# Kernel tuning notes

Measured on AMD Instinct MI355X. Metric: run time of the kernel, lower is better.

Reference implementation:

```python
"""Two-layer chunk-causal hybrid encoder trunk.

Even layers: one combined input projection feeding two parallel head groups,
  (A) chunked gMLP spatial gating (4 groups, 128-position blocks, block-lower-triangular
      chunk mask) and (B) Conformer convolution module (GLU -> causal depthwise conv(31)
      -> LayerNorm -> swish). Outputs are concatenated into one output projection.
Odd layers: S5-style block-diagonal complex state-space layer (groups of 16 channels,
  64-dim complex diagonal state per group, ZOH, associative scan) -> GELU -> GLU output
  projection.
Every layer then cross-attends (4 heads) into the memory tokens and runs a SwiGLU FFN.
Pre-RMSNorm on every sub-layer, plain residual adds, final RMSNorm.

Inputs:  x (BATCH, SEQ, D_MODEL), mem (BATCH, MEM_LEN, D_MODEL), plus parameters.
Output:  (BATCH, SEQ, D_MODEL).
"""
import math
import jax, jax.numpy as jnp
from jax import lax

D_MODEL = 1024
BATCH = 8
SEQ = 4096
DEPTH = 2

CHUNK = 64
MEM_LEN = 256
EPS = 1e-6
A_WIDTH = 512
A_GROUPS = 4
A_GROUP_DIM = A_WIDTH // A_GROUPS
GMLP_BLOCK = 128
B_WIDTH = 512
CONV_WIDTH = 31
MIX_WIDTH = A_WIDTH + B_WIDTH
IN_WIDTH = 2 * A_WIDTH + 2 * B_WIDTH
C_WIDTH = 512
C_GROUP_CH = 16
C_GROUPS = C_WIDTH // C_GROUP_CH
C_STATE = 64
DT_MIN = 1e-3
DT_MAX = 1e-1
CA_HEADS = 4
CA_HEAD_DIM = D_MODEL // CA_HEADS
FFN_HIDDEN = -(-8 * D_MODEL // (3 * 256)) * 256
N_EVEN = (DEPTH + 1) // 2
N_ODD = DEPTH // 2


def rmsnorm(x, g):
    xf = x.astype(jnp.float32)
    y = xf * lax.rsqrt(jnp.mean(xf * xf, axis=-1, keepdims=True) + EPS)
    return (y * g.astype(jnp.float32)).astype(x.dtype)


def layernorm(x, g=None, b=None):
    xf = x.astype(jnp.float32)
    mu = jnp.mean(xf, axis=-1, keepdims=True)
    xc = xf - mu
    y = xc * lax.rsqrt(jnp.mean(xc * xc, axis=-1, keepdims=True) + EPS)
    if g is not None:
        y = y * g.astype(jnp.float32) + b.astype(jnp.float32)
    return y.astype(x.dtype)


def gmlp_spatial_gate(u, v, w_s, b_s):
    bn, s, _ = v.shape
    v = layernorm(v)
    v = v.reshape(bn, s // GMLP_BLOCK, GMLP_BLOCK, A_GROUPS, A_GROUP_DIM)
    chunk_id = jnp.arange(GMLP_BLOCK) // CHUNK
    mask = chunk_id[None, :] <= chunk_id[:, None]
    w = jnp.where(mask[None], w_s, jnp.zeros_like(w_s))
    sg = jnp.einsum('gij,bnjgc->bnigc', w, v) + b_s.T[None, None, :, :, None]
    return u * sg.reshape(bn, s, A_WIDTH)


def conformer_conv(a, g, conv_w, conv_b, ln_g, ln_b):
    h = a * jax.nn.sigmoid(g)
    h = lax.conv_general_dilated(
        h, conv_w[:, None, :].astype(h.dtype), window_strides=(1,),
        padding=[(CONV_WIDTH - 1, 0)], dimension_numbers=('NWC', 'WIO', 'NWC'),
        feature_group_count=B_WIDTH) + conv_b
    h = layernorm(h, ln_g, ln_b)
    return jax.nn.silu(h)


def _complex_affine_combine(e1, e2):
    a1r, a1i, b1r, b1i = e1
    a2r, a2i, b2r, b2i = e2
    ar = a1r * a2r - a1i * a2i
    ai = a1r * a2i + a1i * a2r
    br = a2r * b1r - a2i * b1i + b2r
    bi = a2r * b1i + a2i * b1r + b2i
    return (ar, ai, br, bi)


def s5_layer(u, lam_re, lam_im, log_dt, b_re, b_im, c_re, c_im, d_skip):
    bn, s, _ = u.shape
    f32 = jnp.float32
    uf = u.astype(f32)
    dt = jnp.exp(log_dt.astype(f32))[:, None]
    lr = lam_re.astype(f32)
    li = lam_im.astype(f32)
    mag = jnp.exp(lr * dt)
    ar = mag * jnp.cos(li * dt)
    ai = mag * jnp.sin(li * dt)
    den = lr * lr + li * li
    qr = ((ar - 1.0) * lr + ai * li) / den
    qi = (ai * lr - (ar - 1.0) * li) / den
    br_ = b_re.astype(f32)
    bi_ = b_im.astype(f32)
    bbr = qr[..., None] * br_ - qi[..., None] * bi_
    bbi = qr[..., None] * bi_ + qi[..., None] * br_
    ug = uf.reshape(bn, s, C_GROUPS, C_GROUP_CH).transpose(1, 0, 2, 3)
    bu_r = jnp.einsum('sbgc,gpc->sbgp', ug, bbr)
    bu_i = jnp.einsum('sbgc,gpc->sbgp', ug, bbi)
    a_r = jnp.broadcast_to(ar[None, None], (s, 1, C_GROUPS, C_STATE))
    a_i = jnp.broadcast_to(ai[None, None], (s, 1, C_GROUPS, C_STATE))
    _, _, xr, xi = lax.associative_scan(_complex_affine_combine, (a_r, a_i, bu_r, bu_i), axis=0)
    y = (jnp.einsum('sbgp,gcp->sbgc', xr, c_re.astype(f32))
         - jnp.einsum('sbgp,gcp->sbgc', xi, c_im.astype(f32)))
    y = y.transpose(1, 0, 2, 3).reshape(bn, s, C_WIDTH) + d_skip.astype(f32) * uf
    return y.astype(u.dtype)


def cross_attention(xn, memn, wq, wk, wv, wo):
    bn, s, _ = xn.shape
    m = memn.shape[1]
    q = (xn @ wq).reshape(bn, s, CA_HEADS, CA_HEAD_DIM)
    k = (memn @ wk).reshape(bn, m, CA_HEADS, CA_HEAD_DIM)
    v = (memn @ wv).reshape(bn, m, CA_HEADS, CA_HEAD_DIM)
    sc = jnp.einsum('bshd,bmhd->bhsm', q, k).astype(jnp.float32) * (CA_HEAD_DIM ** -0.5)
    p = jax.nn.softmax(sc, axis=-1).astype(v.dtype)
    o = jnp.einsum('bhsm,bmhd->bshd', p, v).reshape(bn, s, D_MODEL)
    return o @ wo


def swiglu(xn, wg, wu, wd):
    return (jax.nn.silu(xn @ wg) * (xn @ wu)) @ wd


def setup_inputs(seed: int = 0) -> dict:
    key = jax.random.key(seed)
    ks = iter(jax.random.split(key, 48))

    def nrm(shape, scale):
        return jax.random.normal(next(ks), shape, jnp.float32) * scale

    def gain(shape):
        return 1.0 + nrm(shape, 0.02)

    d, h = D_MODEL, FFN_HIDDEN
    inp = {}
    inp['x'] = nrm((BATCH, SEQ, d), 1.0)
    inp['mem'] = nrm((BATCH, MEM_LEN, d), 1.0)
    inp['e_norm'] = gain((N_EVEN, d))
    inp['e_w_in'] = nrm((N_EVEN, d, IN_WIDTH), d ** -0.5)
    inp['e_gmlp_w'] = nrm((N_EVEN, A_GROUPS, GMLP_BLOCK, GMLP_BLOCK), 0.5 * GMLP_BLOCK ** -0.5)
    inp['e_gmlp_b'] = gain((N_EVEN, A_GROUPS, GMLP_BLOCK))
    inp['e_conv_w'] = nrm((N_EVEN, CONV_WIDTH, B_WIDTH), CONV_WIDTH ** -0.5)
    inp['e_conv_b'] = nrm((N_EVEN, B_WIDTH), 0.02)
    inp['e_conv_ln_g'] = gain((N_EVEN, B_WIDTH))
    inp['e_conv_ln_b'] = nrm((N_EVEN, B_WIDTH), 0.02)
    inp['e_w_out'] = nrm((N_EVEN, MIX_WIDTH, d), MIX_WIDTH ** -0.5)
    inp['o_norm'] = gain((N_ODD, d))
    inp['o_w_in'] = nrm((N_ODD, d, C_WIDTH), d ** -0.5)
    inp['o_lam_re'] = -0.5 + nrm((N_ODD, C_GROUPS, C_STATE), 0.01)
    inp['o_lam_im'] = (math.pi * jnp.arange(C_STATE, dtype=jnp.float32))[None, None, :] + nrm((N_ODD, C_GROUPS, C_STATE), 0.01)
    inp['o_log_dt'] = jax.random.uniform(next(ks), (N_ODD, C_GROUPS), jnp.float32, math.log(DT_MIN), math.log(DT_MAX))
    inp['o_b_re'] = nrm((N_ODD, C_GROUPS, C_STATE, C_GROUP_CH), (2 * C_GROUP_CH) ** -0.5)
    inp['o_b_im'] = nrm((N_ODD, C_GROUPS, C_STATE, C_GROUP_CH), (2 * C_GROUP_CH) ** -0.5)
    inp['o_c_re'] = nrm((N_ODD, C_GROUPS, C_GROUP_CH, C_STATE), (2 * C_STATE) ** -0.5)
    inp['o_c_im'] = nrm((N_ODD, C_GROUPS, C_GROUP_CH, C_STATE), (2 * C_STATE) ** -0.5)
    inp['o_d'] = gain((N_ODD, C_WIDTH))
    inp['o_w_out'] = nrm((N_ODD, C_WIDTH, 2 * d), C_WIDTH ** -0.5)
    inp['ca_norm'] = gain((DEPTH, d))
    inp['ca_mem_norm'] = gain((DEPTH, d))
    inp['ca_wq'] = nrm((DEPTH, d, d), d ** -0.5)
    inp['ca_wk'] = nrm((DEPTH, d, d), d ** -0.5)
    inp['ca_wv'] = nrm((DEPTH, d, d), d ** -0.5)
    inp['ca_wo'] = nrm((DEPTH, d, d), d ** -0.5)
    inp['ffn_norm'] = gain((DEPTH, d))
    inp['ffn_w_gate'] = nrm((DEPTH, d, h), d ** -0.5)
    inp['ffn_w_up'] = nrm((DEPTH, d, h), d ** -0.5)
    inp['ffn_w_down'] = nrm((DEPTH, h, d), h ** -0.5)
    inp['final_norm'] = gain((d,))
    return inp


def reference(x, mem, e_norm, e_w_in, e_gmlp_w, e_gmlp_b, e_conv_w, e_conv_b, e_conv_ln_g,
              e_conv_ln_b, e_w_out, o_norm, o_w_in, o_lam_re, o_lam_im, o_log_dt, o_b_re,
              o_b_im, o_c_re, o_c_im, o_d, o_w_out, ca_norm, ca_mem_norm, ca_wq, ca_wk, ca_wv,
              ca_wo, ffn_norm, ffn_w_gate, ffn_w_up, ffn_w_down, final_norm):
    for i in range(DEPTH):
        j = i // 2
        if i % 2 == 0:
            hn = rmsnorm(x, e_norm[j])
            proj = hn @ e_w_in[j]
            a_u, a_v, b_a, b_g = jnp.split(proj, [A_WIDTH, 2 * A_WIDTH, 2 * A_WIDTH + B_WIDTH], axis=-1)
            out_a = gmlp_spatial_gate(jax.nn.gelu(a_u), jax.nn.gelu(a_v), e_gmlp_w[j], e_gmlp_b[j])
            out_b = conformer_conv(b_a, b_g, e_conv_w[j], e_conv_b[j], e_conv_ln_g[j], e_conv_ln_b[j])
            mix = jnp.concatenate([out_a, out_b], axis=-1) @ e_w_out[j]
        else:
            hn = rmsnorm(x, o_norm[j])
            u = hn @ o_w_in[j]
            y = s5_layer(u, o_lam_re[j], o_lam_im[j], o_log_dt[j], o_b_re[j], o_b_im[j],
                         o_c_re[j], o_c_im[j], o_d[j])
            o = jax.nn.gelu(y) @ o_w_out[j]
            mix = o[..., :D_MODEL] * jax.nn.sigmoid(o[..., D_MODEL:])
        x = x + mix
        x = x + cross_attention(rmsnorm(x, ca_norm[i]), rmsnorm(mem, ca_mem_norm[i]),
                                ca_wq[i], ca_wk[i], ca_wv[i], ca_wo[i])
        x = x + swiglu(rmsnorm(x, ffn_norm[i]), ffn_w_gate[i], ffn_w_up[i], ffn_w_down[i])
    return rmsnorm(x, final_norm)
```

## Files before the change

### kernel.hip

```cpp
#include <hip/hip_runtime.h>
#include <hip/hip_cooperative_groups.h>
#include <cstdio>
#include <cstdint>
namespace cg = cooperative_groups;

#ifndef MK_MULTI
#define MK_MULTI 0
#endif
#ifndef MK_ALIGN
#define MK_ALIGN true
#endif
#ifndef MK_CGSYNC
#define MK_CGSYNC 0
#endif

#define LAS __attribute__((address_space(3)))
typedef unsigned short bf16_t;
typedef short bf16x8 __attribute__((ext_vector_type(8)));
typedef float f32x4 __attribute__((ext_vector_type(4)));
typedef float f32x2 __attribute__((ext_vector_type(2)));
typedef unsigned u32x4 __attribute__((ext_vector_type(4)));
typedef unsigned u32x2 __attribute__((ext_vector_type(2)));

constexpr int T = 32768, D = 1024, SEQ = 4096, NB = 8, MT = 2048, FH = 2816;
constexpr float EPS = 1e-6f;
constexpr int SL = 32;
constexpr int NCH = T / SL;
constexpr int AK = SL * 16 + 128;

constexpr size_t MiB = 1u << 20;
constexpr size_t WS_WIN0 = 0, WS_WOUT0 = 4 * MiB, WS_WOIN = 6 * MiB, WS_WOOUT = 7 * MiB, WS_WQ = 9 * MiB, WS_WK = 13 * MiB, WS_WV = 17 * MiB, WS_WO = 21 * MiB;
constexpr size_t WS_WGU = 25 * MiB, WS_WD = 47 * MiB, WS_GW = 58 * MiB, WS_AL = 59 * MiB, WS_BT3 = 60 * MiB, WS_GM = 80 * MiB, WS_MEMN = 88 * MiB, WS_KL = 92 * MiB, WS_VL = 100 * MiB;
constexpr size_t WS_XB = 110 * MiB, WS_QO = 174 * MiB, WS_P = 238 * MiB, WS_R0 = 302 * MiB;
constexpr size_t WS_WQK = WS_P, WS_WVO = WS_P + 32 * MiB;
constexpr size_t WS_HM = WS_R0, WS_U = WS_R0, WS_V = WS_R0 + 32 * MiB, WS_H = WS_R0 + 64 * MiB, WS_MIX = WS_R0 + 96 * MiB;
constexpr size_t WS_ACOMB = WS_R0, WS_XLOC = WS_R0 + 40 * MiB, WS_Y = WS_R0 + 56 * MiB;
constexpr size_t WS_SS = WS_R0 + 176 * MiB, WS_VST = WS_SS + 2 * MiB, WS_BAR = WS_VST + 1 * MiB, WS_END = WS_BAR + 1 * MiB;
constexpr size_t WGU_L = (size_t)2 * FH * D * 2, WD_L = (size_t)D * FH * 2, WSQ_L = (size_t)D * D * 2;

constexpr int RING_BYTES = 131072, XCH_OFF = RING_BYTES, MISC_OFF = RING_BYTES + 8192, LDS_BYTES = 147456;

__device__ __forceinline__ unsigned cvt_pk_bf16(float lo, float hi) { unsigned r; asm volatile("v_cvt_pk_bf16_f32 %0, %1, %2" : "=v"(r) : "v"(lo), "v"(hi)); return r; }
__device__ __forceinline__ float bf2f(unsigned short b) { return __builtin_bit_cast(float, (unsigned)b << 16); }
__device__ __forceinline__ float bflo(unsigned w) { return __builtin_bit_cast(float, w << 16); }
__device__ __forceinline__ float bfhi(unsigned w) { return __builtin_bit_cast(float, w & 0xffff0000u); }
__device__ __forceinline__ float sigmoid_f(float x) { return __builtin_amdgcn_rcpf(1.0f + __expf(-x)); }
__device__ __forceinline__ float silu_f(float x) { return x * sigmoid_f(x); }
__device__ __forceinline__ float gelu_f(float x) { return x * sigmoid_f(1.5957691216f * (x + 0.044715f * x * x * x)); }
typedef unsigned long long u64;
__device__ __forceinline__ void fx_add(u64* p, float q) { atomicAdd(p, (u64)(long long)(q * 16777216.0f)); }
__device__ __forceinline__ float fx_get(const u64* p) { return (float)(long long)(*p) * (1.0f / 16777216.0f); }
__device__ __forceinline__ float wave_sum(float v) {
#pragma unroll
    for (int o = 1; o < 64; o <<= 1) v += __shfl_xor(v, o);
    return v;
}
__device__ __forceinline__ u32x4 pack8(f32x4 a, f32x4 b) { u32x4 w; w.x = cvt_pk_bf16(a[0], a[1]); w.y = cvt_pk_bf16(a[2], a[3]); w.z = cvt_pk_bf16(b[0], b[1]); w.w = cvt_pk_bf16(b[2], b[3]); return w; }

namespace pg8 {
constexpr int BM = 256, BK = 64, HALF = 128, HTB = HALF * BK * 2, NXCD = 8, WGM = 8;
__device__ __forceinline__ int lds_byte(int r, int c) { const int st = (r >> 4) * 2 + (c >> 5), rr = r & 15, cc = c & 31, ob = rr * 64 + cc * 2; return st * 1024 + (ob ^ (((ob >> 9) & 1) << 5)); }
__device__ __forceinline__ void stage_rc(int b, int& R, int& C) { const int st = b / 1024, sb = b % 1024, swz = sb ^ (((sb >> 9) & 1) << 5); R = (st >> 1) * 16 + swz / 64; C = (st & 1) * 32 + (swz % 64) / 2; }
__device__ __forceinline__ int perm32(int rho) { const int n = rho >> 4, i = rho & 15; return 8 * (i >> 2) + 4 * n + (i & 3); }
// ... 288 lines not shown
__device__ __forceinline__ unsigned xb_ld(unsigned* p)              { return __hip_atomic_load(p, __ATOMIC_RELAXED, __HIP_MEMORY_SCOPE_AGENT); }
__device__ __forceinline__ unsigned xb_add(unsigned* p, unsigned v) { return __hip_atomic_fetch_add(p, v, __ATOMIC_RELAXED, __HIP_MEMORY_SCOPE_AGENT); }
__device__ __forceinline__ unsigned xb_xcc_id() { return (unsigned)__builtin_amdgcn_s_getreg((3 << 11) | 20) & 0xFu; }
#define XB_SPIN(cond, bar) do { unsigned _sp = 0; while (cond) { __builtin_amdgcn_s_sleep(1); \
    if ((++_sp & 255u) == 0u) { if (xb_ld(&(bar)[XB_TMO])) break; if (_sp > XB_SPIN_CAP) { atomicAdd(&(bar)[XB_TMO], 1u); break; } } } } while (0)
struct XcdBarrier { unsigned* bar; unsigned x; volatile LAS unsigned* st; };
__device__ __forceinline__ XcdBarrier xcd_barrier_post(unsigned* bar, volatile LAS unsigned* st) {
    XcdBarrier b; b.bar = bar; b.x = xb_xcc_id(); b.st = st;
    if (threadIdx.x == 0) (void)xb_add(&bar[XB_XCNT(b.x)], 1u);
    return b;
}
__device__ __forceinline__ void xcd_barrier_complete(unsigned* bar, unsigned x, unsigned& nloc, unsigned& nx) {
    const unsigned G = gridDim.x * gridDim.y * gridDim.z;
    unsigned sum, cnt, mine, sp = 0u;
    for (;;) {
        sum = 0u; cnt = 0u; mine = 0u;
#pragma unroll
        for (unsigned j = 0; j < 16; ++j) { const unsigned c = xb_ld(&bar[XB_XCNT(j)]); sum += c; cnt += (c > 0u) ? 1u : 0u; mine = (j == x) ? c : mine; }
        if (sum == G) break;
        __builtin_amdgcn_s_sleep(1);
        if ((++sp & 255u) == 0u) { if (xb_ld(&bar[XB_TMO])) break; if (sp > XB_SPIN_CAP) { atomicAdd(&bar[XB_TMO], 1u); break; } }
    }
    nloc = mine > 0u ? mine : 1u; nx = cnt > 0u ? cnt : 1u;
}
__device__ __forceinline__ void xcd_barrier(const XcdBarrier& b) {
    asm volatile("s_waitcnt vmcnt(0)" ::: "memory");
    __syncthreads();
    if (threadIdx.x == 0) {
        unsigned* bar = b.bar;
        __builtin_amdgcn_s_waitcnt(0);
        unsigned nloc = b.st[0], nx = b.st[1];
        if (nloc == 0u) { xcd_barrier_complete(bar, b.x, nloc, nx); b.st[0] = nloc; b.st[1] = nx; }
        const unsigned old = xb_add(&bar[XB_XSUB(b.x)], 1u);
        const unsigned gen = old / nloc;
        if (old + 1u == (gen + 1u) * nloc) {
            __builtin_amdgcn_fence(__ATOMIC_RELEASE, "agent");
            asm volatile("s_waitcnt vmcnt(0)" ::: "memory");
            const unsigned og = xb_add(&bar[XB_TOP], 1u);
            const unsigned tg = og / nx;
            if (og + 1u == (tg + 1u) * nx) xb_add(&bar[XB_TOPGEN], 1u);
            else XB_SPIN(xb_ld(&bar[XB_TOPGEN]) == tg, bar);
            __builtin_amdgcn_fence(__ATOMIC_ACQUIRE, "agent");
            xb_add(&bar[XB_XGEN(b.x)], 1u);
            asm volatile("s_waitcnt vmcnt(0)" ::: "memory");
        } else {
            XB_SPIN(xb_ld(&bar[XB_XGEN(b.x)]) == gen, bar);
            __builtin_amdgcn_fence(__ATOMIC_ACQUIRE, "agent");
            asm volatile("s_waitcnt vmcnt(0)" ::: "memory");
        }
    }
    __syncthreads();
}

constexpr int NBF = 1;
struct ConvP { const float* W; bf16_t* WT; const float* gain; int K, ldn, cs, nblk, mode, roff, r; };
__device__ __forceinline__ void conv_load(const ConvP& p, float (&v)[32], int lane) {
    const int nkb = p.K / 64, kb = (p.r / NBF) % nkb, nb = (p.r / (NBF * nkb)) * NBF + p.r % NBF; const float* src = p.W + (size_t)(64 * kb + (lane >> 5)) * p.ldn + p.cs + 32 * nb + (lane & 31);
#pragma unroll
    for (int i = 0; i < 32; ++i) v[i] = src[(size_t)(2 * i) * p.ldn];
}
__device__ __forceinline__ void conv_store(const ConvP& p, const float (&v)[32], LAS float* scr, int lane) {
    const int nkb = p.K / 64, kb = (p.r / NBF) % nkb, nb = (p.r / (NBF * nkb)) * NBF + p.r % NBF, k0 = 64 * kb, c0 = 32 * nb, c = lane & 7;
    f32x4 g0 = {1.f, 1.f, 1.f, 1.f}, g1 = g0;
    if (p.gain) { g0 = *(const f32x4*)(p.gain + k0 + 8 * c); g1 = *(const f32x4*)(p.gain + k0 + 8 * c + 4); }
#pragma unroll
    for (int i = 0; i < 32; ++i) scr[(2 * i + (lane >> 5)) * 33 + (lane & 31)] = v[i];
    asm volatile("s_waitcnt lgkmcnt(0)" ::: "memory");
    const int drow = p.roff + (p.mode == 0 ? c0 : ((c0 >> 7) * 256 + (p.mode - 1) * 128 + (c0 & 127)));
#pragma unroll
    for (int j = 0; j < 4; ++j) { const int n = (lane >> 3) + 8 * j; const LAS float* s = scr + (8 * c) * 33 + n;
        u32x4 o; o.x = cvt_pk_bf16(s[0 * 33] * g0[0], s[1 * 33] * g0[1]); o.y = cvt_pk_bf16(s[2 * 33] * g0[2], s[3 * 33] * g0[3]); o.z = cvt_pk_bf16(s[4 * 33] * g1[0], s[5 * 33] * g1[1]); o.w = cvt_pk_bf16(s[6 * 33] * g1[2], s[7 * 33] * g1[3]);
        *(u32x4*)(p.WT + (size_t)(drow + n) * p.K + k0 + 8 * c) = o; }
    asm volatile("s_waitcnt lgkmcnt(0)" ::: "memory");
}
template <bool NORM, int R> __device__ __forceinline__ void rows_to_bf16(const float* x0, bf16_t* o0, u64* ssq, int lane) {
    f32x4 v[R][4]; float s[R];
#pragma unroll
    for (int r = 0; r < R; ++r) { const f32x4* xr = (const f32x4*)(x0 + (size_t)r * D) + lane;
#pragma unroll
        for (int j = 0; j < 4; ++j) v[r][j] = xr[64 * j]; }
#pragma unroll
    for (int r = 0; r < R; ++r) { float a = 0.f;
#pragma unroll
        for (int j = 0; j < 4; ++j) a += (v[r][j][0] * v[r][j][0] + v[r][j][1] * v[r][j][1]) + (v[r][j][2] * v[r][j][2] + v[r][j][3] * v[r][j][3]);
        s[r] = wave_sum(a); }
#pragma unroll
    for (int r = 0; r < R; ++r) { const float rs = NORM ? rsqrtf(s[r] * (1.0f / D) + EPS) : 1.0f; u32x2* o = (u32x2*)(o0 + (size_t)r * D) + lane;
#pragma unroll
        for (int j = 0; j < 4; ++j) { u32x2 w; w.x = cvt_pk_bf16(v[r][j][0] * rs, v[r][j][1] * rs); w.y = cvt_pk_bf16(v[r][j][2] * rs, v[r][j][3] * rs); o[64 * j] = w; }
        if (ssq && lane == 0) ssq[r] = (u64)(long long)(s[r] * 16777216.0f); }
}
__device__ __forceinline__ void cis_f(float ang, float& c, float& s) {
    float rev = ang * 0.15915494309189535f; rev = rev - rintf(rev);
    const float x = rev * 6.283185307179586f;
    const float h = x * 0.25f, h2 = h * h;
    float sh = h * (1.0f + h2 * (-1.6666667e-1f + h2 * (8.3333333e-3f + h2 * (-1.9841270e-4f + h2 * 2.7557319e-6f))));
    float ch = 1.0f + h2 * (-0.5f + h2 * (4.1666667e-2f + h2 * (-1.3888889e-3f + h2 * (2.4801587e-5f + h2 * -2.7557319e-7f))));
    float s2 = 2.f * sh * ch, c2 = 1.f - 2.f * sh * sh;
    s = 2.f * s2 * c2; c = 1.f - 2.f * s2 * s2;
}
__device__ __forceinline__ void s5_setup(int g, LAS unsigned char* lds, const float* lam_re, const float* lam_im, const float* log_dt, const float* b_re, const float* b_im, const float* c_re, const float* c_im,
                                         bf16_t* BT3, bf16_t* GM, float* AL, int tid) {
    LAS float* pwr = (LAS float*)lds; LAS float* pwi = pwr + 33 * 64; LAS float* Bbr = pwi + 33 * 64; LAS float* Bbi = Bbr + 1024; LAS float* Cr = Bbi + 1024; LAS float* Ci = Cr + 1024; LAS float* Kd = Ci + 1024;
    const float dt = __expf(log_dt[g]);
    for (int idx = tid; idx < 33 * 64; idx += 512) { const int d = idx >> 6, p = idx & 63; const float lr = lam_re[g * 64 + p], li = lam_im[g * 64 + p];
        const float mag = __expf(lr * dt * (float)d); float c, s; cis_f(li * dt * (float)d, c, s); pwr[idx] = mag * c; pwi[idx] = mag * s; }
    for (int idx = tid; idx < 1024; idx += 512) { const int p = idx >> 4; const float lr = lam_re[g * 64 + p], li = lam_im[g * 64 + p];
        const float mag = __expf(lr * dt); float c, s; cis_f(li * dt, c, s); const float ar = mag * c, ai = mag * s, den = lr * lr + li * li;
        const float qr = ((ar - 1.0f) * lr + ai * li) / den, qi = (ai * lr - (ar - 1.0f) * li) / den;
        const float br = b_re[g * 1024 + idx], bi = b_im[g * 1024 + idx];
        Bbr[idx] = qr * br - qi * bi; Bbi[idx] = qr * bi + qi * br;
        Cr[idx] = c_re[g * 1024 + idx]; Ci[idx] = c_im[g * 1024 + idx]; }
    __syncthreads();
    for (int idx = tid; idx < 32 * 256; idx += 512) { const int d = idx >> 8, co = (idx >> 4) & 15, ci = idx & 15; float a = 0.f;
        for (int p = 0; p < 64; ++p) { const float cr = Cr[co * 64 + p], cim = Ci[co * 64 + p], pr = pwr[d * 64 + p], pi = pwi[d * 64 + p];
            const float tr = cr * pr - cim * pi, ti = cr * pi + cim * pr; a += tr * Bbr[p * 16 + ci] - ti * Bbi[p * 16 + ci]; }
        Kd[idx] = a; }
    __syncthreads();
    bf16_t* bt = BT3 + (size_t)g * 512 * AK;
    for (int idx = tid; idx < 512 * (AK / 8); idx += 512) { const int n = idx / (AK / 8), q = idx % (AK / 8), kk0 = q * 8, k = n >> 4, co = n & 15; float v[8];
        if (kk0 < 512) { const int j = kk0 >> 4, ci0 = kk0 & 15;
#pragma unroll
            for (int e = 0; e < 8; ++e) v[e] = (j <= k) ? Kd[(k - j) * 256 + co * 16 + ci0 + e] : 0.f;
        } else { const int p0 = kk0 - 512;
#pragma unroll
            for (int e = 0; e < 8; ++e) { const int p = (p0 & 63) + e; const float cr = Cr[co * 64 + p], cim = Ci[co * 64 + p], pr = pwr[(k + 1) * 64 + p], pi = pwi[(k + 1) * 64 + p];
// ... 65 lines not shown
        const int t0 = unit * 32;
#pragma unroll
        for (int e = 0; e < 8; ++e) { const int q = tid + 512 * e; if (q < 62 * 64) *(LAS u32x4*)(hin + (q >> 6) * 512 + (q & 63) * 8) = pre[e]; }
        if (unit + stride < nunits) CONV_PREFETCH(unit + stride);
        __syncthreads();
#pragma unroll 1
        for (int tg = 0; tg < 4; ++tg) { float x[38];
#pragma unroll
            for (int r = 0; r < 38; ++r) x[r] = bf2f(hin[(tg * 8 + r) * 512 + tid]);
#pragma unroll
            for (int o = 0; o < 8; ++o) { float a = bias;
#pragma unroll
                for (int k = 0; k < 31; ++k) a += w[k] * x[o + k];
                cout[(tg * 8 + o) * 516 + tid] = a; } }
        __syncthreads();
#pragma unroll 1
        for (int tt = 0; tt < 4; ++tt) { const int row = wid * 4 + tt; const f32x4 v0 = *(const LAS f32x4*)(cout + row * 516 + lane * 8), v1 = *(const LAS f32x4*)(cout + row * 516 + lane * 8 + 4);
            const float mean = wave_sum((v0[0] + v0[1]) + (v0[2] + v0[3]) + (v1[0] + v1[1]) + (v1[2] + v1[3])) * (1.0f / 512.0f);
            const f32x4 d0 = v0 - mean, d1 = v1 - mean;
            const float var = wave_sum((d0[0] * d0[0] + d0[1] * d0[1]) + (d0[2] * d0[2] + d0[3] * d0[3]) + (d1[0] * d1[0] + d1[1] * d1[1]) + (d1[2] * d1[2] + d1[3] * d1[3])) * (1.0f / 512.0f);
            const float rstd = rsqrtf(var + EPS);
            f32x4 y0 = d0 * rstd * g0 + b0, y1 = d1 * rstd * g1 + b1;
#pragma unroll
            for (int e = 0; e < 4; ++e) { y0[e] = silu_f(y0[e]); y1[e] = silu_f(y1[e]); }
            *(u32x4*)(MIX + (size_t)(t0 + row) * 1024 + 512 + lane * 8) = pack8(y0, y1); }
    }
    __syncthreads();
#undef CONV_PREFETCH
}

struct Args { const float* in[33]; float* out; unsigned char* ws; int ph_lo, ph_hi; };
constexpr int NPHASE = 28;

typedef const __attribute__((address_space(4))) Args* KArgP;
__device__ __forceinline__ KArgP fresh_args() { KArgP p = (KArgP)__builtin_amdgcn_kernarg_segment_ptr(); asm volatile("" : "+s"(p)); return p; }

__global__ void __launch_bounds__(512, 2) trunk_fwd(Args args_unused) {
    extern __shared__ __attribute__((aligned(16))) unsigned char lds_raw[];
    LAS unsigned char* lds = (LAS unsigned char*)lds_raw;
    cg::grid_group grid = cg::this_grid();
    { volatile LAS unsigned* MISC0 = (volatile LAS unsigned*)(lds + MISC_OFF); if (threadIdx.x < 32) MISC0[threadIdx.x] = 0u; }
    __syncthreads();
    int lo, hi;
    { KArgP ap = fresh_args(); lo = ap->ph_lo; hi = ap->ph_hi; }
#if !MK_MULTI && !MK_CGSYNC
    { KArgP ap = fresh_args(); (void)xcd_barrier_post((unsigned*)(ap->ws + WS_BAR), (volatile LAS unsigned*)(lds + MISC_OFF) + 8); }
#endif
    int nsync = 0;
#if MK_MULTI
#define SEAM(k) do { } while (0)
#elif MK_CGSYNC
#define SEAM(k) do { if (rep_ + 1 == nrep_ && (k) + 1 < hi) grid.sync(); } while (0)
#else
#define SEAM(k) do { if (rep_ + 1 == nrep_ && (k) + 1 < hi) { if (hi > 1000) grid.sync(); else { KArgP ap_ = fresh_args(); XcdBarrier xb_; xb_.bar = (unsigned*)(ap_->ws + WS_BAR); xb_.x = xb_xcc_id(); xb_.st = (volatile LAS unsigned*)(lds + MISC_OFF) + 8; xcd_barrier(xb_); } ++nsync; } } while (0)
#endif
#ifndef ONLY
#define ONLY -1
#endif
#ifndef REPMASK
#define REPMASK 0
#endif
#define PHASE(id, k) if ((ONLY < 0 || ONLY == (id)) && lo <= (k) && (k) < hi) for (int rep_ = 0, nrep_ = (((REPMASK) >> (id)) & 1) ? 2 : 1; rep_ < nrep_; ++rep_)
    (void)nsync;
#define LOCALS KArgP ap = fresh_args(); unsigned char* ws = ap->ws; float* out = ap->out; const float* x_in = ap->in[0]; \
    int tid_ = threadIdx.x, G_ = gridDim.x, bx_ = blockIdx.x; asm volatile("" : "+v"(tid_), "+s"(G_), "+s"(bx_)); \
    const int tid = tid_, lane = tid & 63, wave = __builtin_amdgcn_readfirstlane(tid >> 6), G = G_, bx = bx_, gw = bx * 8 + wave, NGW = G * 8; \
    bf16_t* XB = (bf16_t*)(ws + WS_XB); u64* SS = (u64*)(ws + WS_SS); u64* VST = (u64*)(ws + WS_VST); bf16_t* QO = (bf16_t*)(ws + WS_QO); \
    bf16_t* HM = (bf16_t*)(ws + WS_HM); bf16_t* MEMN = (bf16_t*)(ws + WS_MEMN); bf16_t* KL = (bf16_t*)(ws + WS_KL); bf16_t* VL = (bf16_t*)(ws + WS_VL); \
    bf16_t* U = (bf16_t*)(ws + WS_U); bf16_t* V = (bf16_t*)(ws + WS_V); bf16_t* H = (bf16_t*)(ws + WS_H); bf16_t* MIX = (bf16_t*)(ws + WS_MIX); \
    bf16_t* AC = (bf16_t*)(ws + WS_ACOMB); float* XL = (float*)(ws + WS_XLOC); bf16_t* Y = (bf16_t*)(ws + WS_Y); u64* SSa = SS + (size_t)(3 * l) * T; \
    (void)out; (void)x_in; (void)lane; (void)gw; (void)NGW; (void)XB; (void)VST; (void)QO; (void)HM; (void)MEMN; (void)KL; (void)VL; (void)U; (void)V; (void)H; (void)MIX; (void)AC; (void)XL; (void)Y; (void)SSa; (void)wave;

    PHASE(0, 0) { const int l = 0; LOCALS
        { f32x4* z = (f32x4*)(SS + T); const int n4 = 7 * T * 2 / 4; for (int i = bx * 512 + tid; i < n4; i += G * 512) z[i] = (f32x4){0.f, 0.f, 0.f, 0.f};
          f32x4* z2 = (f32x4*)VST; const int m4 = 2 * T * 2 / 4; for (int i = bx * 512 + tid; i < m4; i += G * 512) z2[i] = (f32x4){0.f, 0.f, 0.f, 0.f}; }
        LAS float* scr = (LAS float*)(lds + wave * 16384);
#define CONVJOB(Wp, K_, ldn_, cs_, nc_, WTp, mode_, roff_, gain_) { const int nblk_ = (nc_) / 32, cnt_ = ((K_) / 64) * nblk_; \
            if (r >= 0 && r < cnt_) { cp.W = (Wp); cp.WT = (bf16_t*)(WTp); cp.gain = (gain_); cp.K = (K_); cp.ldn = (ldn_); cp.cs = (cs_); cp.nblk = nblk_; cp.mode = (mode_); cp.roff = (roff_); cp.r = r; } r -= cnt_; }
#define CONVLOOKUP(cp, it_) { int r = (it_); \
            CONVJOB(ap->in[3], 1024, 2048, 0, 1024, ws + WS_WIN0, 0, 0, ap->in[2]); \
            CONVJOB(ap->in[3], 1024, 2048, 1024, 512, ws + WS_WIN0, 1, 1024, ap->in[2]); \
            CONVJOB(ap->in[3], 1024, 2048, 1536, 512, ws + WS_WIN0, 2, 1024, ap->in[2]); \
            CONVJOB(ap->in[10], 1024, 1024, 0, 1024, ws + WS_WOUT0, 0, 0, nullptr); \
            CONVJOB(ap->in[12], 1024, 512, 0, 512, ws + WS_WOIN, 0, 0, ap->in[11]); \
            CONVJOB(ap->in[21], 512, 2048, 0, 1024, ws + WS_WOOUT, 1, 0, nullptr); \
            CONVJOB(ap->in[21], 512, 2048, 1024, 1024, ws + WS_WOOUT, 2, 0, nullptr); \
            _Pragma("unroll") for (int l2 = 0; l2 < 2; ++l2) { \
                CONVJOB(ap->in[25] + (size_t)l2 * D * D, 1024, 1024, 0, 1024, ws + WS_WK + l2 * WSQ_L, 0, 0, ap->in[23] + l2 * D); \
                CONVJOB(ap->in[26] + (size_t)l2 * D * D, 1024, 1024, 0, 1024, ws + WS_WV + l2 * WSQ_L, 0, 0, ap->in[23] + l2 * D); \
                CONVJOB(ap->in[27] + (size_t)l2 * D * D, 1024, 1024, 0, 1024, ws + WS_WO + l2 * WSQ_L, 0, 0, nullptr); \
                CONVJOB(ap->in[29] + (size_t)l2 * D * FH, 1024, FH, 0, FH, ws + WS_WGU + l2 * WGU_L, 1, 0, ap->in[28] + l2 * D); \
                CONVJOB(ap->in[30] + (size_t)l2 * D * FH, 1024, FH, 0, FH, ws + WS_WGU + l2 * WGU_L, 2, 0, ap->in[28] + l2 * D); \
                CONVJOB(ap->in[31] + (size_t)l2 * FH * D, FH, 1024, 0, 1024, ws + WS_WD + l2 * WD_L, 0, 0, nullptr); } }
        constexpr int NITEMS = 512 + 256 + 256 + 512 + 256 + 256 + 256 + 2 * (3 * 512 + 3 * 1408);
        for (int it = gw; it < NITEMS; it += 4 * NGW) {
            ConvP c0{}, c1{}, c2{}, c3{}; float v0[32], v1[32], v2[32], v3[32];
            const bool h1 = it + NGW < NITEMS, h2 = it + 2 * NGW < NITEMS, h3 = it + 3 * NGW < NITEMS;
            { ConvP cp{}; CONVLOOKUP(cp, it); c0 = cp; } conv_load(c0, v0, lane);
            if (h1) { ConvP cp{}; CONVLOOKUP(cp, it + NGW); c1 = cp; conv_load(c1, v1, lane); }
            if (h2) { ConvP cp{}; CONVLOOKUP(cp, it + 2 * NGW); c2 = cp; conv_load(c2, v2, lane); }
            if (h3) { ConvP cp{}; CONVLOOKUP(cp, it + 3 * NGW); c3 = cp; conv_load(c3, v3, lane); }
            conv_store(c0, v0, scr, lane);
            if (h1) conv_store(c1, v1, scr, lane);
            if (h2) conv_store(c2, v2, scr, lane);
            if (h3) conv_store(c3, v3, scr, lane);
        }
        { const int nb5 = (G > 64) ? G - 32 : G;
          if (bx < nb5) { const int NW5 = nb5 * 8;
              for (int m = gw * 4; m < T; m += NW5 * 4) rows_to_bf16<false, 4>(x_in + (size_t)m * D, XB + (size_t)m * D, SS + m, lane);
              for (int m = gw * 4; m < MT; m += NW5 * 4) rows_to_bf16<true, 4>(ap->in[1] + (size_t)m * D, MEMN + (size_t)m * D, nullptr, lane); } }
        for (int i = bx * 512 + tid; i < 2 * D * D / 8; i += G * 512) { const int l2 = i / (D * D / 8), e = (i % (D * D / 8)) * 8, k = e >> 10; const float gk = ap->in[22][l2 * D + k];
            const f32x4 a = *(const f32x4*)(ap->in[24] + (size_t)l2 * D * D + e), b = *(const f32x4*)(ap->in[24] + (size_t)l2 * D * D + e + 4);
            *(u32x4*)((bf16_t*)(ws + WS_WQ) + (size_t)l2 * D * D + e) = pack8(a * gk, b * gk); }
        { bf16_t* GW = (bf16_t*)(ws + WS_GW); const float* w = ap->in[4];
          for (int i = bx * 512 + tid; i < 4 * 128 * 128 / 2; i += G * 512) { const int e = 2 * i, ii = (e >> 7) & 127, jj = e & 127; const bool keep = (jj >> 6) <= (ii >> 6);
              ((unsigned*)GW)[i] = keep ? cvt_pk_bf16(w[e], w[e + 1]) : 0u; } }
        __syncthreads();
        for (int g = G - 1 - bx; g < 32; g += G)
            s5_setup(g, lds, ap->in[13], ap->in[14], ap->in[15], ap->in[16], ap->in[17], ap->in[18], ap->in[19], (bf16_t*)(ws + WS_BT3), (bf16_t*)(ws + WS_GM), (float*)(ws + WS_AL), tid);
        SEAM(0);
    }
    PHASE(1, 1) { const int l = 0; LOCALS
        { pg8::Gemm g{MEMN, (const bf16_t*)(ws + WS_WK), D, D, D, 2, 0, 0, (long)D * D, 0}; pg8::Sched S; S.init(MT / 256, D / 256, 2, G, bx);
          pg8::EpiStore E{KL, D, 2, (long)MT * D, 0, nullptr, 1.0f}; pg8::gemm_phase<MK_ALIGN>(lds, g, S, E, tid); }
        { pg8::Gemm g{MEMN, (const bf16_t*)(ws + WS_WV), D, D, D, 2, 0, 0, (long)D * D, 0}; pg8::Sched S; S.init(MT / 256, D / 256, 2, G, (bx + G / 2) % G);
          pg8::EpiStore E{VL, D, 2, (long)MT * D, 0, nullptr, 1.0f}; pg8::gemm_phase<MK_ALIGN>(lds, g, S, E, tid); }
        SEAM(1);
    }
    PHASE(17, 2) { const int l = 0; LOCALS
#pragma unroll 1
        for (int l2 = 0; l2 < 2; ++l2) {
            { pg8::Gemm g{KL + (size_t)l2 * MT * D, (const bf16_t*)(ws + WS_WQ) + (size_t)l2 * D * D, D, D, 256, 4, 256, 256L * D, 256, 0}; pg8::Sched S; S.init(1, 4, 32, G, bx);
              pg8::EpiStore E{(bf16_t*)(ws + WS_WQK) + (size_t)l2 * 8 * D * D, D, 4, 256L * D, (long)D * D, nullptr, 1.0f}; pg8::gemm_phase<MK_ALIGN>(lds, g, S, E, tid); }
            { pg8::Gemm g{(const bf16_t*)(ws + WS_WO) + (size_t)l2 * D * D, VL + (size_t)l2 * MT * D, D, D, 256, 4, 256, 0, 256, 256L * D}; pg8::Sched S; S.init(4, 1, 32, G, (bx + G / 2) % G);
              pg8::EpiStore E{(bf16_t*)(ws + WS_WVO) + (size_t)l2 * 8 * D * D, D, 4, 256, (long)D * D, nullptr, 1.0f}; pg8::gemm_phase<MK_ALIGN>(lds, g, S, E, tid); }
        }
        SEAM(2);
    }
#pragma unroll 1
    for (int l = 0; l < 2; ++l) {
        const int pb = 3 + 12 * l;
        if (l == 0) {
            PHASE(2, pb + 0) { LOCALS
                pg8::Gemm g{XB, (const bf16_t*)(ws + WS_WIN0), D, D, D, 1, 0, 0, 0, 0}; pg8::Sched S; S.init(T / 256, 2048 / 256, 1, G, bx);
                pg8::EpiIn0 E{SSa, U, V, H, VST}; pg8::gemm_phase<MK_ALIGN>(lds, g, S, E, tid);
                SEAM(pb + 0);
            }
            PHASE(3, pb + 1) { LOCALS
                for (int i = bx; i < 1024; i += G) gmlp_unit(i, lds, U, V, VST, (const bf16_t*)(ws + WS_GW), ap->in[5], MIX, tid);
                conv_units(bx, G, 1024, lds, H, ap->in[6], ap->in[7], ap->in[8], ap->in[9], MIX, tid);
                SEAM(pb + 1);
            }
            PHASE(4, pb + 2) { LOCALS
                pg8::Gemm g{MIX, (const bf16_t*)(ws + WS_WOUT0), D, D, D, 1, 0, 0, 0, 0}; pg8::Sched S; S.init(T / 256, D / 256, 1, G, bx);
                pg8::EpiRes<false> E{XB, SSa + T, 0}; pg8::gemm_phase<MK_ALIGN>(lds, g, S, E, tid);
                SEAM(pb + 2);
            }
        } else {
            PHASE(5, pb + 0) { LOCALS
                pg8::Gemm g{XB, (const bf16_t*)(ws + WS_WOIN), D, D, D, 1, 0, 0, 0, 0}; pg8::Sched S; S.init(T / 256, 512 / 256, 1, G, bx);
                pg8::EpiOin E{SSa, AC}; pg8::gemm_phase<MK_ALIGN>(lds, g, S, E, tid);
                SEAM(pb + 0);
            }
            PHASE(6, pb + 1) { LOCALS
                pg8::Gemm g{AC, (const bf16_t*)(ws + WS_GM), AK, 512, 512, 32, (long)NCH * AK, 0, 256L * 512, 0}; pg8::Sched S; S.init(NCH / 256, 1, 32, G, bx);
                pg8::EpiS5State E{XL}; pg8::gemm_phase<MK_ALIGN>(lds, g, S, E, tid);
                SEAM(pb + 1);
            }
            PHASE(7, pb + 2) { LOCALS
                if (wave == 0) {
                    const int idx = bx * 64 + lane;
                    if (idx < NB * 32 * 64) { const int p = idx & 63, g = (idx >> 6) & 31, b = idx >> 11;
                        const float* AL = (const float*)(ws + WS_AL); const float ar = AL[(g * 64 + p) * 2], ai = AL[(g * 64 + p) * 2 + 1];
                        const float* xl = XL + (size_t)g * NCH * 128 + (size_t)(b * (SEQ / SL)) * 128; bf16_t* ac = AC + (size_t)g * NCH * AK + (size_t)(b * (SEQ / SL)) * AK + 512;
                        float xr = 0.f, xi = 0.f;
#pragma unroll 1
                        for (int c0 = 0; c0 < SEQ / SL; c0 += 32) { float lr[32], li[32];
#pragma unroll
                            for (int i = 0; i < 32; ++i) { lr[i] = xl[(size_t)(c0 + i) * 128 + p]; li[i] = xl[(size_t)(c0 + i) * 128 + 64 + p]; }
#pragma unroll
                            for (int i = 0; i < 32; ++i) { const unsigned pk = cvt_pk_bf16(xr, xi); ac[(size_t)(c0 + i) * AK + p] = (bf16_t)(pk & 0xffffu); ac[(size_t)(c0 + i) * AK + 64 + p] = (bf16_t)(pk >> 16);
                                const float nr = ar * xr - ai * xi + lr[i], ni = ar * xi + ai * xr + li[i]; xr = nr; xi = ni; } }
                    }
                }
                SEAM(pb + 2);
            }
            PHASE(8, pb + 3) { LOCALS
                pg8::Gemm g{AC, (const bf16_t*)(ws + WS_BT3), AK, AK, AK, 32, (long)NCH * AK, 0, 512L * AK, 0}; pg8::Sched S; S.init(NCH / 256, 2, 32, G, bx);
                pg8::EpiS5Out E{AC, ap->in[20], Y}; pg8::gemm_phase<MK_ALIGN>(lds, g, S, E, tid);
                SEAM(pb + 3);
            }
            PHASE(9, pb + 4) { LOCALS
                pg8::Gemm g{Y, (const bf16_t*)(ws + WS_WOOUT), 512, 512, 512, 1, 0, 0, 0, 0}; pg8::Sched S; S.init(T / 256, 2048 / 256, 1, G, bx);
                pg8::EpiRes<true> E{XB, SSa + T, 0}; pg8::gemm_phase<MK_ALIGN>(lds, g, S, E, tid);
                SEAM(pb + 4);
            }
        }
        PHASE(10, pb + 5) { LOCALS
            pg8::Gemm g{XB, (const bf16_t*)(ws + WS_WQK) + (size_t)l * 8 * D * D, D, D, D, 8, (long)SEQ * D, 0, (long)D * D, 0}; pg8::Sched S; S.init(SEQ / 256, D / 256, 8, G, bx);
            pg8::EpiSoftmax E{QO, SSa + T}; pg8::gemm_phase<true>(lds, g, S, E, tid);
            SEAM(pb + 5);
        }
        PHASE(13, pb + 6) { LOCALS
            pg8::Gemm g{QO, (const bf16_t*)(ws + WS_WVO) + (size_t)l * 8 * D * D, D, D, D, 8, (long)SEQ * D, 0, (long)D * D, 0}; pg8::Sched S; S.init(SEQ / 256, D / 256, 8, G, bx);
            pg8::EpiRes<false> E{XB, SSa + 2 * T, SEQ}; pg8::gemm_phase<MK_ALIGN>(lds, g, S, E, tid);
            SEAM(pb + 6);
        }
        PHASE(14, pb + 9) { LOCALS
            pg8::Gemm g{XB, (const bf16_t*)(ws + WS_WGU + l * WGU_L), D, D, D, 1, 0, 0, 0, 0}; pg8::Sched S; S.init(T / 256, 2 * FH / 256, 1, G, bx);
            pg8::EpiFfn1 E{SSa + 2 * T, HM}; pg8::gemm_phase<MK_ALIGN>(lds, g, S, E, tid);
            SEAM(pb + 9);
        }
        PHASE(15, pb + 10) { LOCALS
            pg8::Gemm g{HM, (const bf16_t*)(ws + WS_WD + l * WD_L), FH, FH, FH, 1, 0, 0, 0, 0}; pg8::Sched S; S.init(T / 256, D / 256, 1, G, bx);
            pg8::EpiRes<false> E{XB, SSa + 3 * T, 0}; pg8::gemm_phase<MK_ALIGN>(lds, g, S, E, tid);
            SEAM(pb + 10);
        }
    }
    PHASE(16, 27) { const int l = 0; LOCALS
        const u64* ssf = SS + (size_t)6 * T; const float* gf = ap->in[32];
        const f32x4 ga = *(const f32x4*)(gf + 8 * lane), gb = *(const f32x4*)(gf + 8 * lane + 4), gc = *(const f32x4*)(gf + 512 + 8 * lane), gd = *(const f32x4*)(gf + 512 + 8 * lane + 4);
        for (int m = gw * 4; m < T; m += NGW * 4) { u32x4 v[4][2]; float rs[4];
#pragma unroll
            for (int r = 0; r < 4; ++r) { rs[r] = rsqrtf(fx_get(ssf + m + r) * (1.0f / D) + EPS); const bf16_t* xr = XB + (size_t)(m + r) * D + 8 * lane; v[r][0] = *(const u32x4*)xr; v[r][1] = *(const u32x4*)(xr + 512); }
#pragma unroll
            for (int r = 0; r < 4; ++r) { float* orow = out + (size_t)(m + r) * D + 8 * lane; f32x4 a0, a1, b0, b1; pg8::unpack8(v[r][0], a0, a1); pg8::unpack8(v[r][1], b0, b1);
                *(f32x4*)orow = a0 * rs[r] * ga; *(f32x4*)(orow + 4) = a1 * rs[r] * gb; *(f32x4*)(orow + 512) = b0 * rs[r] * gc; *(f32x4*)(orow + 516) = b1 * rs[r] * gd; } }
    }
}

extern "C" void kernel_launch(void* const* d_in, const int* in_sizes, int n_in, void* d_out, int out_size, void* d_ws, size_t ws_size, hipStream_t stream) {
    static int grid = 0;
    if (grid == 0) {
        if (n_in != 33 || in_sizes[0] != T * D || out_size != T * D || ws_size < WS_END) { fprintf(stderr, "kernel_launch: unexpected shapes (n_in %d, in0 %d, out %d, ws %zu < %zu)\n", n_in, n_in > 0 ? in_sizes[0] : -1, out_size, ws_size, (size_t)WS_END); grid = -1; return; }
        int dev = 0, cus = 0, per_cu = 0;
        hipGetDevice(&dev); hipDeviceGetAttribute(&cus, hipDeviceAttributeMultiprocessorCount, dev);
        if (hipFuncSetAttribute((const void*)trunk_fwd, hipFuncAttributeMaxDynamicSharedMemorySize, LDS_BYTES) != hipSuccess) { fprintf(stderr, "kernel_launch: hipFuncSetAttribute failed\n"); grid = -1; return; }
        if (hipOccupancyMaxActiveBlocksPerMultiprocessor(&per_cu, (const void*)trunk_fwd, 512, LDS_BYTES) != hipSuccess || per_cu < 1) { fprintf(stderr, "kernel_launch: occupancy query says %d\n", per_cu); per_cu = 1; }
        (void)hipGetLastError();
        grid = cus * 1;
        if (grid <= 0) grid = 256;
    }
    if (grid < 0) return;
    Args a{};
    for (int i = 0; i < 33; ++i) a.in[i] = (const float*)d_in[i];
    a.out = (float*)d_out; a.ws = (unsigned char*)d_ws;
#if !MK_MULTI && !MK_CGSYNC
    (void)hipMemsetAsync((char*)d_ws + WS_BAR, 0, XCD_BAR_WORDS * 4, stream);
#endif
#if MK_MULTI
    for (int p = 0; p < NPHASE; ++p) {
        if (p == 6 || p == 7 || p == 10 || p == 11 || p == 14 || p == 22 || p == 23 || p == 26) continue;
        a.ph_lo = p; a.ph_hi = p + 1; void* kargs[] = {&a};
        hipError_t e = hipLaunchCooperativeKernel((const void*)trunk_fwd, dim3(grid), dim3(512), kargs, LDS_BYTES, stream);
        if (e != hipSuccess) { fprintf(stderr, "kernel_launch: launch of phase %d failed: %s\n", p, hipGetErrorString(e)); break; }
    }
#else
    a.ph_lo = 0; a.ph_hi = NPHASE; void* kargs[] = {&a};
    hipError_t e = hipLaunchCooperativeKernel((const void*)trunk_fwd, dim3(grid), dim3(512), kargs, LDS_BYTES, stream);
    if (e != hipSuccess) fprintf(stderr, "kernel_launch: cooperative launch failed: %s (grid %d)\n", hipGetErrorString(e), grid);
#endif
}
```

Measured before the change: 2.033 ms.

## Fold K/V and weight-fold GEMMs into later phases; widen weight conversion tiles

The memory K/V projection GEMMs now run inside the first input-projection phase, and the folded WQK/WVO GEMMs run inside the gMLP/conv phase. This removes two standalone phases and their grid-wide barriers. The fp32-to-bf16 weight transpose/convert prep now uses 128-column tiles with float4 loads instead of 32-column tiles with scalar loads. That changes the unrolling from four items per wave to one item per wave. A BARPROBE macro, off by default, is also added to double the barrier for timing experiments.

```diff
diff --git a/kernel.hip b/kernel.hip
--- a/kernel.hip
+++ b/kernel.hip
@@ -9,6 +9,9 @@
 #endif
 #ifndef MK_ALIGN
 #define MK_ALIGN true
+#endif
+#ifndef BARPROBE
+#define BARPROBE 0
 #endif
 #ifndef MK_CGSYNC
 #define MK_CGSYNC 0
@@ -403,26 +406,31 @@
     __syncthreads();
 }
 
-constexpr int NBF = 1;
 struct ConvP { const float* W; bf16_t* WT; const float* gain; int K, ldn, cs, nblk, mode, roff, r; };
-__device__ __forceinline__ void conv_load(const ConvP& p, float (&v)[32], int lane) {
-    const int nkb = p.K / 64, kb = (p.r / NBF) % nkb, nb = (p.r / (NBF * nkb)) * NBF + p.r % NBF; const float* src = p.W + (size_t)(64 * kb + (lane >> 5)) * p.ldn + p.cs + 32 * nb + (lane & 31);
-#pragma unroll
-    for (int i = 0; i < 32; ++i) v[i] = src[(size_t)(2 * i) * p.ldn];
-}
-__device__ __forceinline__ void conv_store(const ConvP& p, const float (&v)[32], LAS float* scr, int lane) {
-    const int nkb = p.K / 64, kb = (p.r / NBF) % nkb, nb = (p.r / (NBF * nkb)) * NBF + p.r % NBF, k0 = 64 * kb, c0 = 32 * nb, c = lane & 7;
+__device__ __forceinline__ void conv_load(const ConvP& p, f32x4 (&v)[32], int lane) {
+    const int nkb = p.K / 64, kb = p.r % nkb, nb = p.r / nkb; const float* src = p.W + (size_t)(64 * kb + (lane >> 5)) * p.ldn + p.cs + 128 * nb + 4 * (lane & 31);
+#pragma unroll
+    for (int i = 0; i < 32; ++i) v[i] = *(const f32x4*)(src + (size_t)(2 * i) * p.ldn);
+}
+__device__ __forceinline__ void conv_store(const ConvP& p, const f32x4 (&v)[32], LAS float* scr, int lane) {
+    const int nkb = p.K / 64, kb = p.r % nkb, nb = p.r / nkb, k0 = 64 * kb, c = lane & 7;
     f32x4 g0 = {1.f, 1.f, 1.f, 1.f}, g1 = g0;
     if (p.gain) { g0 = *(const f32x4*)(p.gain + k0 + 8 * c); g1 = *(const f32x4*)(p.gain + k0 + 8 * c + 4); }
-#pragma unroll
-    for (int i = 0; i < 32; ++i) scr[(2 * i + (lane >> 5)) * 33 + (lane & 31)] = v[i];
-    asm volatile("s_waitcnt lgkmcnt(0)" ::: "memory");
-    const int drow = p.roff + (p.mode == 0 ? c0 : ((c0 >> 7) * 256 + (p.mode - 1) * 128 + (c0 & 127)));
-#pragma unroll
-    for (int j = 0; j < 4; ++j) { const int n = (lane >> 3) + 8 * j; const LAS float* s = scr + (8 * c) * 33 + n;
-        u32x4 o; o.x = cvt_pk_bf16(s[0 * 33] * g0[0], s[1 * 33] * g0[1]); o.y = cvt_pk_bf16(s[2 * 33] * g0[2], s[3 * 33] * g0[3]); o.z = cvt_pk_bf16(s[4 * 33] * g1[0], s[5 * 33] * g1[1]); o.w = cvt_pk_bf16(s[6 * 33] * g1[2], s[7 * 33] * g1[3]);
-        *(u32x4*)(p.WT + (size_t)(drow + n) * p.K + k0 + 8 * c) = o; }
-    asm volatile("s_waitcnt lgkmcnt(0)" ::: "memory");
+#pragma unroll 1
+    for (int sb = 0; sb < 4; ++sb) {
+        if (((lane & 31) >> 3) == sb) {
+#pragma unroll
+            for (int i = 0; i < 32; ++i)
+#pragma unroll
+                for (int e = 0; e < 4; ++e) scr[(2 * i + (lane >> 5)) * 33 + 4 * (lane & 7) + e] = v[i][e]; }
+        asm volatile("s_waitcnt lgkmcnt(0)" ::: "memory");
+        const int c0 = 128 * nb + 32 * sb, drow = p.roff + (p.mode == 0 ? c0 : ((c0 >> 7) * 256 + (p.mode - 1) * 128 + (c0 & 127)));
+#pragma unroll
+        for (int j = 0; j < 4; ++j) { const int n = (lane >> 3) + 8 * j; const LAS float* s = scr + (8 * c) * 33 + n;
+            u32x4 o; o.x = cvt_pk_bf16(s[0 * 33] * g0[0], s[1 * 33] * g0[1]); o.y = cvt_pk_bf16(s[2 * 33] * g0[2], s[3 * 33] * g0[3]); o.z = cvt_pk_bf16(s[4 * 33] * g1[0], s[5 * 33] * g1[1]); o.w = cvt_pk_bf16(s[6 * 33] * g1[2], s[7 * 33] * g1[3]);
+            *(u32x4*)(p.WT + (size_t)(drow + n) * p.K + k0 + 8 * c) = o; }
+        asm volatile("s_waitcnt lgkmcnt(0)" ::: "memory");
+    }
 }
 template <bool NORM, int R> __device__ __forceinline__ void rows_to_bf16(const float* x0, bf16_t* o0, u64* ssq, int lane) {
     f32x4 v[R][4]; float s[R];
@@ -594,7 +602,7 @@
 #elif MK_CGSYNC
 #define SEAM(k) do { if (rep_ + 1 == nrep_ && (k) + 1 < hi) grid.sync(); } while (0)
 #else
-#define SEAM(k) do { if (rep_ + 1 == nrep_ && (k) + 1 < hi) { if (hi > 1000) grid.sync(); else { KArgP ap_ = fresh_args(); XcdBarrier xb_; xb_.bar = (unsigned*)(ap_->ws + WS_BAR); xb_.x = xb_xcc_id(); xb_.st = (volatile LAS unsigned*)(lds + MISC_OFF) + 8; xcd_barrier(xb_); } ++nsync; } } while (0)
+#define SEAM(k) do { if (rep_ + 1 == nrep_ && (k) + 1 < hi) { if (hi > 1000) grid.sync(); else { KArgP ap_ = fresh_args(); XcdBarrier xb_; xb_.bar = (unsigned*)(ap_->ws + WS_BAR); xb_.x = xb_xcc_id(); xb_.st = (volatile LAS unsigned*)(lds + MISC_OFF) + 8; xcd_barrier(xb_); if (BARPROBE) xcd_barrier(xb_); } ++nsync; } } while (0)
 #endif
 #ifndef ONLY
 #define ONLY -1
@@ -617,7 +625,7 @@
         { f32x4* z = (f32x4*)(SS + T); const int n4 = 7 * T * 2 / 4; for (int i = bx * 512 + tid; i < n4; i += G * 512) z[i] = (f32x4){0.f, 0.f, 0.f, 0.f};
           f32x4* z2 = (f32x4*)VST; const int m4 = 2 * T * 2 / 4; for (int i = bx * 512 + tid; i < m4; i += G * 512) z2[i] = (f32x4){0.f, 0.f, 0.f, 0.f}; }
         LAS float* scr = (LAS float*)(lds + wave * 16384);
-#define CONVJOB(Wp, K_, ldn_, cs_, nc_, WTp, mode_, roff_, gain_) { const int nblk_ = (nc_) / 32, cnt_ = ((K_) / 64) * nblk_; \
+#define CONVJOB(Wp, K_, ldn_, cs_, nc_, WTp, mode_, roff_, gain_) { const int nblk_ = (nc_) / 128, cnt_ = ((K_) / 64) * nblk_; \
             if (r >= 0 && r < cnt_) { cp.W = (Wp); cp.WT = (bf16_t*)(WTp); cp.gain = (gain_); cp.K = (K_); cp.ldn = (ldn_); cp.cs = (cs_); cp.nblk = nblk_; cp.mode = (mode_); cp.roff = (roff_); cp.r = r; } r -= cnt_; }
 #define CONVLOOKUP(cp, it_) { int r = (it_); \
             CONVJOB(ap->in[3], 1024, 2048, 0, 1024, ws + WS_WIN0, 0, 0, ap->in[2]); \
@@ -634,19 +642,8 @@
                 CONVJOB(ap->in[29] + (size_t)l2 * D * FH, 1024, FH, 0, FH, ws + WS_WGU + l2 * WGU_L, 1, 0, ap->in[28] + l2 * D); \
                 CONVJOB(ap->in[30] + (size_t)l2 * D * FH, 1024, FH, 0, FH, ws + WS_WGU + l2 * WGU_L, 2, 0, ap->in[28] + l2 * D); \
                 CONVJOB(ap->in[31] + (size_t)l2 * FH * D, FH, 1024, 0, 1024, ws + WS_WD + l2 * WD_L, 0, 0, nullptr); } }
-        constexpr int NITEMS = 512 + 256 + 256 + 512 + 256 + 256 + 256 + 2 * (3 * 512 + 3 * 1408);
-        for (int it = gw; it < NITEMS; it += 4 * NGW) {
-            ConvP c0{}, c1{}, c2{}, c3{}; float v0[32], v1[32], v2[32], v3[32];
-            const bool h1 = it + NGW < NITEMS, h2 = it + 2 * NGW < NITEMS, h3 = it + 3 * NGW < NITEMS;
-            { ConvP cp{}; CONVLOOKUP(cp, it); c0 = cp; } conv_load(c0, v0, lane);
-            if (h1) { ConvP cp{}; CONVLOOKUP(cp, it + NGW); c1 = cp; conv_load(c1, v1, lane); }
-            if (h2) { ConvP cp{}; CONVLOOKUP(cp, it + 2 * NGW); c2 = cp; conv_load(c2, v2, lane); }
-            if (h3) { ConvP cp{}; CONVLOOKUP(cp, it + 3 * NGW); c3 = cp; conv_load(c3, v3, lane); }
-            conv_store(c0, v0, scr, lane);
-            if (h1) conv_store(c1, v1, scr, lane);
-            if (h2) conv_store(c2, v2, scr, lane);
-            if (h3) conv_store(c3, v3, scr, lane);
-        }
+        constexpr int NITEMS = (512 + 256 + 256 + 512 + 256 + 256 + 256 + 2 * (3 * 512 + 3 * 1408)) / 4;
+        for (int it = gw; it < NITEMS; it += NGW) { ConvP c0{}; f32x4 v0[32]; { ConvP cp{}; CONVLOOKUP(cp, it); c0 = cp; } conv_load(c0, v0, lane); conv_store(c0, v0, scr, lane); }
         { const int nb5 = (G > 64) ? G - 32 : G;
           if (bx < nb5) { const int NW5 = nb5 * 8;
               for (int m = gw * 4; m < T; m += NW5 * 4) rows_to_bf16<false, 4>(x_in + (size_t)m * D, XB + (size_t)m * D, SS + m, lane);
@@ -662,35 +659,29 @@
             s5_setup(g, lds, ap->in[13], ap->in[14], ap->in[15], ap->in[16], ap->in[17], ap->in[18], ap->in[19], (bf16_t*)(ws + WS_BT3), (bf16_t*)(ws + WS_GM), (float*)(ws + WS_AL), tid);
         SEAM(0);
     }
-    PHASE(1, 1) { const int l = 0; LOCALS
-        { pg8::Gemm g{MEMN, (const bf16_t*)(ws + WS_WK), D, D, D, 2, 0, 0, (long)D * D, 0}; pg8::Sched S; S.init(MT / 256, D / 256, 2, G, bx);
-          pg8::EpiStore E{KL, D, 2, (long)MT * D, 0, nullptr, 1.0f}; pg8::gemm_phase<MK_ALIGN>(lds, g, S, E, tid); }
-        { pg8::Gemm g{MEMN, (const bf16_t*)(ws + WS_WV), D, D, D, 2, 0, 0, (long)D * D, 0}; pg8::Sched S; S.init(MT / 256, D / 256, 2, G, (bx + G / 2) % G);
-          pg8::EpiStore E{VL, D, 2, (long)MT * D, 0, nullptr, 1.0f}; pg8::gemm_phase<MK_ALIGN>(lds, g, S, E, tid); }
-        SEAM(1);
-    }
-    PHASE(17, 2) { const int l = 0; LOCALS
-#pragma unroll 1
-        for (int l2 = 0; l2 < 2; ++l2) {
-            { pg8::Gemm g{KL + (size_t)l2 * MT * D, (const bf16_t*)(ws + WS_WQ) + (size_t)l2 * D * D, D, D, 256, 4, 256, 256L * D, 256, 0}; pg8::Sched S; S.init(1, 4, 32, G, bx);
-              pg8::EpiStore E{(bf16_t*)(ws + WS_WQK) + (size_t)l2 * 8 * D * D, D, 4, 256L * D, (long)D * D, nullptr, 1.0f}; pg8::gemm_phase<MK_ALIGN>(lds, g, S, E, tid); }
-            { pg8::Gemm g{(const bf16_t*)(ws + WS_WO) + (size_t)l2 * D * D, VL + (size_t)l2 * MT * D, D, D, 256, 4, 256, 0, 256, 256L * D}; pg8::Sched S; S.init(4, 1, 32, G, (bx + G / 2) % G);
-              pg8::EpiStore E{(bf16_t*)(ws + WS_WVO) + (size_t)l2 * 8 * D * D, D, 4, 256, (long)D * D, nullptr, 1.0f}; pg8::gemm_phase<MK_ALIGN>(lds, g, S, E, tid); }
-        }
-        SEAM(2);
-    }
 #pragma unroll 1
     for (int l = 0; l < 2; ++l) {
         const int pb = 3 + 12 * l;
         if (l == 0) {
             PHASE(2, pb + 0) { LOCALS
                 pg8::Gemm g{XB, (const bf16_t*)(ws + WS_WIN0), D, D, D, 1, 0, 0, 0, 0}; pg8::Sched S; S.init(T / 256, 2048 / 256, 1, G, bx);
-                pg8::EpiIn0 E{SSa, U, V, H, VST}; pg8::gemm_phase<MK_ALIGN>(lds, g, S, E, tid);
+                { pg8::EpiIn0 E{SSa, U, V, H, VST}; pg8::gemm_phase<MK_ALIGN>(lds, g, S, E, tid); }
+                { pg8::Gemm g{MEMN, (const bf16_t*)(ws + WS_WK), D, D, D, 2, 0, 0, (long)D * D, 0}; pg8::Sched S; S.init(MT / 256, D / 256, 2, G, bx);
+                  pg8::EpiStore E{KL, D, 2, (long)MT * D, 0, nullptr, 1.0f}; pg8::gemm_phase<MK_ALIGN>(lds, g, S, E, tid); }
+                { pg8::Gemm g{MEMN, (const bf16_t*)(ws + WS_WV), D, D, D, 2, 0, 0, (long)D * D, 0}; pg8::Sched S; S.init(MT / 256, D / 256, 2, G, (bx + G / 2) % G);
+                  pg8::EpiStore E{VL, D, 2, (long)MT * D, 0, nullptr, 1.0f}; pg8::gemm_phase<MK_ALIGN>(lds, g, S, E, tid); }
                 SEAM(pb + 0);
             }
             PHASE(3, pb + 1) { LOCALS
                 for (int i = bx; i < 1024; i += G) gmlp_unit(i, lds, U, V, VST, (const bf16_t*)(ws + WS_GW), ap->in[5], MIX, tid);
                 conv_units(bx, G, 1024, lds, H, ap->in[6], ap->in[7], ap->in[8], ap->in[9], MIX, tid);
+#pragma unroll 1
+                for (int l2 = 0; l2 < 2; ++l2) {
+                    { pg8::Gemm g{KL + (size_t)l2 * MT * D, (const bf16_t*)(ws + WS_WQ) + (size_t)l2 * D * D, D, D, 256, 4, 256, 256L * D, 256, 0}; pg8::Sched S; S.init(1, 4, 32, G, bx);
+                      pg8::EpiStore E{(bf16_t*)(ws + WS_WQK) + (size_t)l2 * 8 * D * D, D, 4, 256L * D, (long)D * D, nullptr, 1.0f}; pg8::gemm_phase<MK_ALIGN>(lds, g, S, E, tid); }
+                    { pg8::Gemm g{(const bf16_t*)(ws + WS_WO) + (size_t)l2 * D * D, VL + (size_t)l2 * MT * D, D, D, 256, 4, 256, 0, 256, 256L * D}; pg8::Sched S; S.init(4, 1, 32, G, (bx + G / 2) % G);
+                      pg8::EpiStore E{(bf16_t*)(ws + WS_WVO) + (size_t)l2 * 8 * D * D, D, 4, 256, (long)D * D, nullptr, 1.0f}; pg8::gemm_phase<MK_ALIGN>(lds, g, S, E, tid); }
+                }
                 SEAM(pb + 1);
             }
             PHASE(4, pb + 2) { LOCALS
@@ -792,7 +783,7 @@
 #endif
 #if MK_MULTI
     for (int p = 0; p < NPHASE; ++p) {
-        if (p == 6 || p == 7 || p == 10 || p == 11 || p == 14 || p == 22 || p == 23 || p == 26) continue;
+        if (p == 1 || p == 2 || p == 6 || p == 7 || p == 10 || p == 11 || p == 14 || p == 22 || p == 23 || p == 26) continue;
         a.ph_lo = p; a.ph_hi = p + 1; void* kargs[] = {&a};
         hipError_t e = hipLaunchCooperativeKernel((const void*)trunk_fwd, dim3(grid), dim3(512), kargs, LDS_BYTES, stream);
         if (e != hipSuccess) { fprintf(stderr, "kernel_launch: launch of phase %d failed: %s\n", p, hipGetErrorString(e)); break; }
```

Result: no change. 1.996 ms (-1.8%).
